# Kernel optimization log

Measured on AMD Instinct MI355X. Metric: run time of the kernel, lower is better.

## Reference

```python
"""Hybrid interleaved diffusion backbone: 4 layers alternating (A) grouped 2-D Fourier token mixing and (B) bidirectional multi-scale retention. Every branch is widened and SiLU-gated Mamba style, pre-RMSNorm'd and adaLN-modulated. Context tokens form an un-noised prefix that shares all layer weights.
Inputs: x (BATCH, SEQ, D_MODEL) latent tokens, c (BATCH, D_MODEL) conditioning vector,
ctx (BATCH, CTX_LEN, D_MODEL) context tokens, c_ctx (D_MODEL,) learned context modulation vector, plus per-layer weights.
Output: (BATCH, SEQ, D_MODEL) final-RMSNorm'd latent stream.
"""
import jax, jax.numpy as jnp
from jax import lax

D_MODEL = 1024
BATCH = 8
SEQ = 2048
DEPTH = 4

GRID_W = 64
CTX_LEN = 256
N_MIXERS = 2
EXPAND = 2
D_BRANCH = EXPAND * D_MODEL
FNET_GROUPS = 8
FNET_GROUP_DIM = D_BRANCH // FNET_GROUPS
RET_QK_DIM = 256
RET_HEADS = D_MODEL // RET_QK_DIM
RET_V_DIM = D_BRANCH // RET_HEADS
RET_CHUNK = 128
RET_IN_DIM = 2 * RET_HEADS * RET_QK_DIM + 2 * D_BRANCH
ROPE_BASE = 10000.0
EPS = 1e-6
N_FNET_LAYERS = (DEPTH + 1) // 2
N_RET_LAYERS = DEPTH // 2


def rmsnorm(x, g):
    xf = x.astype(jnp.float32)
    y = xf * lax.rsqrt(jnp.mean(xf * xf, axis=-1, keepdims=True) + EPS) * g.astype(jnp.float32)
    return y.astype(x.dtype)


def ada_params(cond, w, b):
    m = jax.nn.silu(cond) @ w + b
    return jnp.split(m, 3, axis=-1)


def fourier_mixer(h, w_in, w_out):
    b, l, _ = h.shape
    u, z = jnp.split(h @ w_in, 2, axis=-1)
    ug = u.astype(jnp.float32).reshape(b, l, FNET_GROUPS, FNET_GROUP_DIM)
    y = jnp.fft.fft2(ug, axes=(1, 3), norm='ortho').real
    y = y.reshape(b, l, D_BRANCH).astype(h.dtype)
    return (y * jax.nn.silu(z)) @ w_out


def axial_rope(t, row, col):
    half = t.shape[-1] // 2
    nf = half // 2
    freqs = ROPE_BASE ** (-jnp.arange(nf, dtype=jnp.float32) / nf)

    def rot(xp, pos):
        ang = pos[:, None] * freqs[None, :]
        cos = jnp.cos(ang)[None, :, None, :]
        sin = jnp.sin(ang)[None, :, None, :]
        x1, x2 = xp[..., :nf], xp[..., nf:]
        return jnp.concatenate([x1 * cos - x2 * sin, x1 * sin + x2 * cos], axis=-1)

    return jnp.concatenate([rot(t[..., :half], row), rot(t[..., half:], col)], axis=-1)


def ret_projections(h, w_in):
    b, l, _ = h.shape
    hq = RET_HEADS * RET_QK_DIM
    p = h @ w_in
    q, k, v, z = jnp.split(p, [hq, 2 * hq, 2 * hq + D_BRANCH], axis=-1)
    q = q.astype(jnp.float32).reshape(b, l, RET_HEADS, RET_QK_DIM)
    k = k.astype(jnp.float32).reshape(b, l, RET_HEADS, RET_QK_DIM) * (RET_QK_DIM ** -0.5)
    v = v.astype(jnp.float32).reshape(b, l, RET_HEADS, RET_V_DIM)
    return q, k, v, z


def chunk_retention(q, k, v, log_g, r0):
    b, h, l, _ = q.shape
    dv = v.shape[-1]
    n = l // RET_CHUNK
    idx = jnp.arange(RET_CHUNK, dtype=jnp.float32)
    diff = idx[:, None] - idx[None, :]
    dec_intra = jnp.where(diff[None] >= 0.0,
                          jnp.exp(jnp.maximum(diff, 0.0)[None] * log_g[:, None, None]), 0.0)
    dec_cross = jnp.exp((idx + 1.0)[None, :] * log_g[:, None])
    dec_state = jnp.exp((RET_CHUNK - 1.0 - idx)[None, :] * log_g[:, None])
    dec_chunk = jnp.exp(RET_CHUNK * log_g)[:, None, None]

    def to_chunks(t):
        return jnp.moveaxis(t.reshape(b, h, n, RET_CHUNK, t.shape[-1]), 2, 0)

    def step(r, qkv):
        qc, kc, vc = qkv
        s = jnp.einsum('bhjd,bhmd->bhjm', qc, kc) * dec_intra
        o = (jnp.einsum('bhjm,bhme->bhje', s, vc)
             + jnp.einsum('bhjd,bhde->bhje', qc, r) * dec_cross[..., None])
        r = dec_chunk * r + jnp.einsum('bhmd,bhme->bhde', kc * dec_state[..., None], vc)
        return r, o

    r, o = lax.scan(step, r0, (to_chunks(q), to_chunks(k), to_chunks(v)))
    o = jnp.moveaxis(o, 0, 2).reshape(b, h, l, dv)
    return o, r


def bi_retention(q, k, v, log_g_f, log_g_b, r0_f, r0_b):
    o_f, r_f = chunk_retention(q, k, v, log_g_f, r0_f)
    flip = lambda t: jnp.flip(t, axis=2)
    o_b, r_b = chunk_retention(flip(q), flip(k), flip(v), log_g_b, r0_b)
    return o_f + flip(o_b), r_f, r_b


def ret_output(o, z, w_out):
    b, h, l, dv = o.shape
    o = o * lax.rsqrt(jnp.mean(o * o, axis=-1, keepdims=True) + EPS)
    o = jnp.transpose(o, (0, 2, 1, 3)).reshape(b, l, h * dv).astype(z.dtype)
    return (o * jax.nn.silu(z)) @ w_out


def retention_mixer(h_lat, h_ctx, w_in, w_out, decay, row, col, need_ctx_out):
    log_g = jnp.log1p(-jnp.exp2(decay.astype(jnp.float32)))
    ql, kl, vl, zl = ret_projections(h_lat, w_in)
    qc, kc, vc, zc = ret_projections(h_ctx, w_in)
    ql = axial_rope(ql, row, col)
    kl = axial_rope(kl, row, col)
    tr = lambda t: jnp.transpose(t, (0, 2, 1, 3))
    b = h_lat.shape[0]
    zeros = jnp.zeros((b, RET_HEADS, RET_QK_DIM, RET_V_DIM), jnp.float32)
    oc, r_f, r_b = bi_retention(tr(qc), tr(kc), tr(vc), log_g[0], log_g[1], zeros, zeros)
    ol, _, _ = bi_retention(tr(ql), tr(kl), tr(vl), log_g[0], log_g[1], r_f, r_b)
    out_lat = ret_output(ol, zl, w_out)
    out_ctx = ret_output(oc, zc, w_out) if need_ctx_out else None
    return out_lat, out_ctx


def setup_inputs(seed: int = 0) -> dict:
    key = jax.random.key(seed)
    ks = jax.random.split(key, 16)
    f32 = jnp.float32
    nrm = lambda k, s: jax.random.normal(k, s, f32)
    return {
        'x': nrm(ks[0], (BATCH, SEQ, D_MODEL)),
        'c': nrm(ks[1], (BATCH, D_MODEL)),
        'ctx': nrm(ks[2], (BATCH, CTX_LEN, D_MODEL)),
        'c_ctx': nrm(ks[3], (D_MODEL,)),
        'norm_g': 1.0 + 0.02 * nrm(ks[4], (DEPTH, D_MODEL)),
        'ada_w': nrm(ks[5], (DEPTH, D_MODEL, 3 * D_MODEL)) * (0.5 * D_MODEL ** -0.5),
        'ada_b': 0.01 * nrm(ks[6], (DEPTH, 3 * D_MODEL)),
        'fnet_w_in': nrm(ks[7], (N_FNET_LAYERS, D_MODEL, 2 * D_BRANCH)) * D_MODEL ** -0.5,
        'fnet_w_out': nrm(ks[8], (N_FNET_LAYERS, D_BRANCH, D_MODEL)) * D_BRANCH ** -0.5,
        'ret_w_in': nrm(ks[9], (N_RET_LAYERS, D_MODEL, RET_IN_DIM)) * D_MODEL ** -0.5,
        'ret_w_out': nrm(ks[10], (N_RET_LAYERS, D_BRANCH, D_MODEL)) * D_BRANCH ** -0.5,
        'ret_decay': (-5.0 - jnp.arange(RET_HEADS, dtype=f32))[None, None, :]
                     + 0.1 * nrm(ks[11], (N_RET_LAYERS, 2, RET_HEADS)),
        'final_g': 1.0 + 0.02 * nrm(ks[12], (D_MODEL,)),
    }


def reference(x, c, ctx, c_ctx, norm_g, ada_w, ada_b, fnet_w_in, fnet_w_out,
              ret_w_in, ret_w_out, ret_decay, final_g):
    n_lat = x.shape[1]
    rows = n_lat // GRID_W
    pos = jnp.arange(rows * GRID_W)
    row = (pos // GRID_W).astype(jnp.float32)
    col = (pos % GRID_W).astype(jnp.float32)
    for i in range(DEPTH):
        last = i == DEPTH - 1
        sh_l, sc_l, gt_l = ada_params(c, ada_w[i], ada_b[i])
        sh_c, sc_c, gt_c = ada_params(c_ctx, ada_w[i], ada_b[i])
        hl = rmsnorm(x, norm_g[i]) * (1.0 + sc_l[:, None, :]) + sh_l[:, None, :]
        hc = rmsnorm(ctx, norm_g[i]) * (1.0 + sc_c) + sh_c
        j = i // N_MIXERS
        if i % N_MIXERS == 0:
            ol = fourier_mixer(hl, fnet_w_in[j], fnet_w_out[j])
            oc = None if last else fourier_mixer(hc, fnet_w_in[j], fnet_w_out[j])
        else:
            ol, oc = retention_mixer(hl, hc, ret_w_in[j], ret_w_out[j], ret_decay[j],
                                     row, col, not last)
        x = x + gt_l[:, None, :] * ol
        if not last:
            ctx = ctx + gt_c * oc
    return rmsnorm(x, final_g)
```

## Files before the change

### kernel.hip

```cpp
#include <hip/hip_runtime.h>
#include <cstdio>
#include <cstdint>

#ifndef MK_PER_PHASE_LAUNCH
#define MK_PER_PHASE_LAUNCH 0
#endif

#define LAS __attribute__((address_space(3)))
#define GAS __attribute__((address_space(1)))
typedef unsigned short bf16_t;
typedef short bf16x8 __attribute__((ext_vector_type(8)));
typedef float f32x4 __attribute__((ext_vector_type(4)));
typedef float f32x16 __attribute__((ext_vector_type(16)));
typedef unsigned u32x4 __attribute__((ext_vector_type(4)));
typedef unsigned u32x2 __attribute__((ext_vector_type(2)));

constexpr int DM = 1024, NB = 8, SEQ = 2048, CTXL = 256, DBR = 2048, NLAYER = 4;
constexpr int NLAT = NB * SEQ, NCTX = NB * CTXL, NTOK = NLAT + NCTX;
constexpr float EPS = 1e-6f;

constexpr size_t MiB = 1u << 20;
constexpr size_t KiB = 1024;
constexpr size_t WS_CTL = 0, CTL_ZERO_BYTES = 64 * KiB;
constexpr size_t WS_ADA = 256 * KiB;
// ... 133 lines not shown
            PG8_WAIT_L(8); PG8_BAR; PG8_WAIT_L(0); PG8_MMA(0, 0, At, B0); PG8_BAR; PG8_SCHED;
            PG8_LDB(B1, 0, 1); PG8_STAGE(PG8_SB(0, 0), b2, voffB);
            PG8_BAR; PG8_WAIT_L(0); PG8_MMA(0, 1, At, B1); PG8_BAR;
            PG8_LDA(At, 0, 1); PG8_STAGE(PG8_SA(0, 0), a2, voffA);
            PG8_BAR; PG8_WAIT_L(0); PG8_MMA(1, 0, At, B0); PG8_BAR; PG8_SCHED;
            PG8_STAGE(PG8_SB(0, 1), b2 + hstepB, voffB);
            PG8_WAIT_V(6); PG8_BAR; PG8_MMA(1, 1, At, B1); PG8_BAR;
            PG8_LDB(B0, 1, 0); PG8_SCHED; PG8_LDA(At, 1, 0); PG8_STAGE(PG8_SA(0, 1), a2 + hstepA, voffA);
            PG8_WAIT_L(8); PG8_BAR; PG8_WAIT_L(0); PG8_MMA(0, 0, At, B0); PG8_BAR; PG8_SCHED;
            PG8_LDB(B1, 1, 1); PG8_STAGE(PG8_SB(1, 0), b3, voffB);
            PG8_BAR; PG8_WAIT_L(0); PG8_MMA(0, 1, At, B1); PG8_BAR;
            PG8_LDA(At, 1, 1); PG8_STAGE(PG8_SA(1, 0), a3, voffA);
            PG8_BAR; PG8_WAIT_L(0); PG8_MMA(1, 0, At, B0); PG8_BAR; PG8_SCHED;
            PG8_STAGE(PG8_SB(1, 1), b3 + hstepB, voffB);
            PG8_WAIT_V(6); PG8_BAR; PG8_MMA(1, 1, At, B1); PG8_BAR;
            }
        }
        if constexpr (ALIGN_EPI) { if (wr == 0) PG8_BAR; }
        E(acc, cur, wr, wc, fr, fq);
        if (!has_next) break;
#pragma unroll
        for (int a = 0; a < 2; ++a)
#pragma unroll
            for (int b = 0; b < 2; ++b)
#pragma unroll
                for (int m = 0; m < 4; ++m)
#pragma unroll
                    for (int n = 0; n < 2; ++n) acc[a][b][m][n] = (f32x4){0.f, 0.f, 0.f, 0.f};
        cur = nxt; cA = nA; cB = nB; ++ui;
        if constexpr (ALIGN_EPI) { if (wr == 1) PG8_BAR; }
    }
    PG8_WAIT_V(0);
    if constexpr (!ALIGN_EPI) { if (wr == 0) PG8_BAR; }
    PG8_BAR;
#undef PG8_SA
#undef PG8_SB
#undef PG8_STAGE
#undef PG8_LDA
#undef PG8_LDB
#undef PG8_MMA
#undef PG8_WAIT_V
#undef PG8_WAIT_L
#undef PG8_BAR
#undef PG8_SCHED
}
}
using pg8::cvt_pk_bf16;
typedef const f32x4 (&AccRef)[2][2][4][2];

struct EpiSilu {
    static constexpr bool PERM = true;
    bf16_t* O; int ldc;
    __device__ __forceinline__ void operator()(AccRef acc, const pg8::Unit& u, int wr, int wc, int fr, int fq) const {
        const int row0 = u.pm * 256 + wr * 64 + fr, col0 = u.pn * 256 + wc * 32 + 8 * fq;
#pragma unroll
        for (int ai = 0; ai < 2; ++ai)
#pragma unroll
            for (int m = 0; m < 4; ++m) { bf16_t* rowp = O + (size_t)(row0 + ai * 128 + m * 16) * ldc + col0;
#pragma unroll
                for (int bj = 0; bj < 2; ++bj) { const f32x4 v0 = acc[ai][bj][m][0], v1 = acc[ai][bj][m][1]; u32x4 w;
                    w.x = cvt_pk_bf16(silu_f(v0[0]), silu_f(v0[1])); w.y = cvt_pk_bf16(silu_f(v0[2]), silu_f(v0[3]));
                    w.z = cvt_pk_bf16(silu_f(v1[0]), silu_f(v1[1])); w.w = cvt_pk_bf16(silu_f(v1[2]), silu_f(v1[3]));
                    *(u32x4*)(rowp + bj * 128) = w; } }
    }
};
struct EpiUT {
    static constexpr bool PERM = true;
    bf16_t* UTl; bf16_t* UTc;
    __device__ __forceinline__ void operator()(AccRef acc, const pg8::Unit& u, int wr, int wc, int fr, int fq) const {
        const int feat0 = u.pm * 256 + wr * 64 + fr; bf16_t* base; int L;
        if (u.pn < 64) { const int b = u.pn >> 3, l0 = (u.pn & 7) * 256; base = UTl + (size_t)b * 2048 * 2048 + l0; L = 2048; }
        else { const int b = u.pn - 64; base = UTc + (size_t)b * 2048 * 256; L = 256; }
        const int col0 = wc * 32 + 8 * fq;
#pragma unroll
        for (int ai = 0; ai < 2; ++ai)
#pragma unroll
            for (int m = 0; m < 4; ++m) { bf16_t* rowp = base + (size_t)(feat0 + ai * 128 + m * 16) * L + col0;
#pragma unroll
                for (int bj = 0; bj < 2; ++bj) { const f32x4 v0 = acc[ai][bj][m][0], v1 = acc[ai][bj][m][1]; u32x4 w;
                    w.x = cvt_pk_bf16(v0[0], v0[1]); w.y = cvt_pk_bf16(v0[2], v0[3]); w.z = cvt_pk_bf16(v1[0], v1[1]); w.w = cvt_pk_bf16(v1[2], v1[3]);
                    *(u32x4*)(rowp + bj * 128) = w; } }
    }
};
struct EpiDft {
    static constexpr bool PERM = true;
    bf16_t* Z; int L; int tok_base;
    __device__ __forceinline__ void operator()(AccRef acc, const pg8::Unit& u, int wr, int wc, int fr, int fq) const {
        const int b = u.pn >> 3, g = u.pn & 7, k0 = u.pm * 128 + wr * 64 + fr, mi0 = wc * 32 + 8 * fq;
#pragma unroll
        for (int m = 0; m < 4; ++m) {
            const int k = k0 + 16 * m; bf16_t* zrow = Z + (size_t)(tok_base + b * L + k) * 2048 + g * 256;
#pragma unroll
            for (int n = 0; n < 2; ++n) {
                const int mi = mi0 + 4 * n; const f32x4 P = acc[0][0][m][n], Q = acc[1][1][m][n];
                const u32x2 s = *(const u32x2*)(zrow + mi);
                float y0 = (mi == 0) ? P[0] : (P[0] - Q[0]);
                u32x2 o; o.x = cvt_pk_bf16(y0 * bflo(s.x), (P[1] - Q[1]) * bfhi(s.x)); o.y = cvt_pk_bf16((P[2] - Q[2]) * bflo(s.y), (P[3] - Q[3]) * bfhi(s.y));
                *(u32x2*)(zrow + mi) = o;
#pragma unroll
                for (int e = 0; e < 4; ++e) if (mi + e >= 1) { const int c = 256 - (mi + e); zrow[c] = (bf16_t)f2bf((P[e] + Q[e]) * bf1(zrow[c])); }
            }
            if (wc == 0 && fq == 0) zrow[128] = (bf16_t)f2bf(acc[0][1][m][0][0] * bf1(zrow[128]));
        }
    }
};
struct EpiResid {
    static constexpr bool PERM = false;
    const float* xin_lat; const float* xin_ctx; float* xout_lat; float* xout_ctx; const float* gate;
    __device__ __forceinline__ void operator()(AccRef acc, const pg8::Unit& u, int wr, int wc, int fr, int fq) const {
        const int row0 = u.pm * 256 + wr * 64 + fr, col0 = u.pn * 256 + wc * 32 + 4 * fq;
        const bool lat = u.pm < 64; const int r = lat ? (u.pm >> 3) : 8;
        const float* xi = lat ? xin_lat : xin_ctx - (size_t)NLAT * DM; float* xo = lat ? xout_lat : xout_ctx - (size_t)NLAT * DM;
        const float* gp = gate + r * 3072 + col0;
        f32x4 gv[2][2];
#pragma unroll
        for (int bj = 0; bj < 2; ++bj)
#pragma unroll
            for (int n = 0; n < 2; ++n) gv[bj][n] = *(const f32x4*)(gp + bj * 128 + n * 16);
#pragma unroll
        for (int ai = 0; ai < 2; ++ai)
#pragma unroll
            for (int m = 0; m < 4; ++m) { const size_t off = (size_t)(row0 + ai * 128 + m * 16) * DM + col0;
#pragma unroll
                for (int bj = 0; bj < 2; ++bj)
#pragma unroll
                    for (int n = 0; n < 2; ++n) { const f32x4 xv = *(const f32x4*)(xi + off + bj * 128 + n * 16);
                        *(f32x4*)(xo + off + bj * 128 + n * 16) = xv + gv[bj][n] * acc[ai][bj][m][n]; }
                asm volatile("" ::: "memory"); }
    }
};
struct EpiQKV {
    static constexpr bool PERM = true;
    bf16_t* Q; bf16_t* K; bf16_t* V; const float* rcos; const float* rsin;
    __device__ __forceinline__ void operator()(AccRef acc, const pg8::Unit& u, int wr, int wc, int fr, int fq) const {
        const int row0 = u.pm * 256 + wr * 64 + fr, c0 = wc * 32 + 8 * fq;
        if (u.pn >= 8) {
#pragma unroll
            for (int ai = 0; ai < 2; ++ai)
#pragma unroll
                for (int m = 0; m < 4; ++m) { bf16_t* rowp = V + (size_t)(row0 + ai * 128 + m * 16) * 2048 + (u.pn - 8) * 256 + c0;
#pragma unroll
                    for (int bj = 0; bj < 2; ++bj) { const f32x4 v0 = acc[ai][bj][m][0], v1 = acc[ai][bj][m][1]; u32x4 w;
                        w.x = cvt_pk_bf16(v0[0], v0[1]); w.y = cvt_pk_bf16(v0[2], v0[3]); w.z = cvt_pk_bf16(v1[0], v1[1]); w.w = cvt_pk_bf16(v1[2], v1[3]);
                        *(u32x4*)(rowp + bj * 128) = w; } }
            return;
        }
        const bool isk = u.pn >= 4, lat = u.pm < 64; const int h = u.pn & 3; bf16_t* dst = isk ? K : Q; const float sc = isk ? 0.0625f : 1.0f;
        const int i0 = 16 * wc + 4 * fq;
#pragma unroll
        for (int ai = 0; ai < 2; ++ai)
#pragma unroll
            for (int m = 0; m < 4; ++m) { const int row = row0 + ai * 128 + m * 16, l = row & 2047; bf16_t* rowp = dst + (size_t)row * 1024 + h * 256 + c0;
#pragma unroll
                for (int bj = 0; bj < 2; ++bj) { f32x4 x1 = acc[ai][bj][m][0], x2 = acc[ai][bj][m][1];
                    if (lat) { const int pos = bj == 0 ? (l >> 6) : (l & 63); const f32x4 cv = *(const f32x4*)(rcos + pos * 64 + i0), sv = *(const f32x4*)(rsin + pos * 64 + i0);
                        const f32x4 o1 = x1 * cv - x2 * sv, o2 = x1 * sv + x2 * cv; x1 = o1; x2 = o2; }
                    x1 = x1 * sc; x2 = x2 * sc; u32x4 w;
                    w.x = cvt_pk_bf16(x1[0], x1[1]); w.y = cvt_pk_bf16(x1[2], x1[3]); w.z = cvt_pk_bf16(x2[0], x2[1]); w.w = cvt_pk_bf16(x2[2], x2[3]);
                    *(u32x4*)(rowp + bj * 128) = w; } }
    }
};
struct EpiZGate {
    static constexpr bool PERM = true;
    const bf16_t* O; const float* rinv; bf16_t* AO;
    __device__ __forceinline__ void operator()(AccRef acc, const pg8::Unit& u, int wr, int wc, int fr, int fq) const {
        const int row0 = u.pm * 256 + wr * 64 + fr, col0 = u.pn * 256 + wc * 32 + 8 * fq, head = u.pn >> 1;
#pragma unroll
        for (int ai = 0; ai < 2; ++ai)
#pragma unroll
            for (int m = 0; m < 4; ++m) { const int row = row0 + ai * 128 + m * 16; const float rv = rinv[row * 4 + head];
#pragma unroll
                for (int bj = 0; bj < 2; ++bj) { const size_t off = (size_t)row * 2048 + col0 + bj * 128; const u32x4 o = *(const u32x4*)(O + off);
                    const f32x4 v0 = acc[ai][bj][m][0], v1 = acc[ai][bj][m][1]; u32x4 w;
                    w.x = cvt_pk_bf16(bflo(o.x) * rv * silu_f(v0[0]), bfhi(o.x) * rv * silu_f(v0[1])); w.y = cvt_pk_bf16(bflo(o.y) * rv * silu_f(v0[2]), bfhi(o.y) * rv * silu_f(v0[3]));
                    w.z = cvt_pk_bf16(bflo(o.z) * rv * silu_f(v1[0]), bfhi(o.z) * rv * silu_f(v1[1])); w.w = cvt_pk_bf16(bflo(o.w) * rv * silu_f(v1[2]), bfhi(o.w) * rv * silu_f(v1[3]));
                    *(u32x4*)(AO + off) = w; } }
    }
};

#define XB_TMO      128
#define XB_XCNT(j)  (256  + 64 * (j))
#define XB_XSUB(j)  (1280 + 64 * (j))
#define XB_XGEN(j)  (2304 + 64 * (j))
#define XB_TOP      3328
#define XB_TOPGEN   3392
// ... 106 lines not shown
    float* ADA = (float*)(ws + WS_ADA);
    const float* c = a.in[1]; const float* cctx = a.in[3]; const float* ada_w = a.in[5]; const float* ada_b = a.in[6];
    LAS float* sl = (LAS float*)F.lds;
    LAS float* part = (LAS float*)(F.lds + 36864);
    bool loaded = false;
#ifndef DBG_P0
#define DBG_P0 3
#endif
    if (DBG_P0 & 1)
    for (int u = F.vcu; u < 192; u += F.G) {
        if (!loaded) { for (int idx = tid; idx < 9 * 1024; idx += 512) { const int r = idx >> 10, k = idx & 1023; const float x = r < 8 ? c[r * 1024 + k] : cctx[k]; sl[idx] = x / (1.f + expf(-x)); } loaded = true; }
        __syncthreads();
        const int i = u / 48, n0 = (u % 48) * 64;
        float acc[9];
#pragma unroll
        for (int r = 0; r < 9; ++r) acc[r] = 0.f;
        const float* wp = ada_w + ((size_t)i * 1024 + wave * 128) * 3072 + n0 + lane;
#pragma unroll 8
        for (int kk = 0; kk < 128; ++kk) { const float wv = wp[(size_t)kk * 3072]; const int k = wave * 128 + kk;
#pragma unroll
            for (int r = 0; r < 9; ++r) acc[r] += sl[r * 1024 + k] * wv; }
#pragma unroll
        for (int r = 0; r < 9; ++r) part[(wave * 9 + r) * 64 + lane] = acc[r];
        __syncthreads();
        for (int idx = tid; idx < 576; idx += 512) { const int r = idx >> 6, l = idx & 63; float s = 0.f;
#pragma unroll
            for (int w = 0; w < 8; ++w) s += part[(w * 9 + r) * 64 + l];
            ADA[(i * 9 + r) * 3072 + n0 + l] = s + ada_b[i * 3072 + n0 + l]; }
    }
    if (!(DBG_P0 & 2)) return;
    const int gt = F.vcu * 512 + tid, NT = F.G * 512;
    float* TC = (float*)(ws + WS_TC);
    for (int idx = gt; idx < 65536; idx += NT) { const int cc = idx >> 8, p = idx & 255; float v;
        if (p < 128) v = cospif((float)((p * cc) & 255) * (1.f / 128.f));
        else if (p == 128) v = (cc & 1) ? -1.f : 1.f;
        else v = sinpif((float)(((p - 128) * cc) & 255) * (1.f / 128.f));
        TC[idx] = v * 0.0625f; }
    float* RC = (float*)(ws + WS_ROPE); float* RS = RC + 4096;
    for (int idx = gt; idx < 4096; idx += NT) { const int pos = idx >> 6, i = idx & 63; const float freq = powf(10000.0f, -(float)i / 64.0f); const float ang = (float)pos * freq;
        RC[idx] = cosf(ang); RS[idx] = sinf(ang); }
    bf16_t* CS256 = (bf16_t*)(ws + WS_CS256);
    for (int idx = gt; idx < 512 * 256; idx += NT) { const int row = idx >> 8, l = idx & 255, kt = row >> 8, hf = (row >> 7) & 1, k = kt * 128 + (row & 127);
        const float x = (float)((k * l) & 255) * (1.f / 128.f); const float v = (hf ? sinpif(x) : cospif(x)) * 0.0625f; CS256[idx] = (bf16_t)f2bf(v); }
}

__device__ __forceinline__ void norm_row(const float* xrow, const float* ng, const float* adar  , bf16_t* orow, int lane) {
    const f32x4* xr = (const f32x4*)xrow + lane;
    f32x4 v[4]; float s = 0.f;
#pragma unroll
    for (int j = 0; j < 4; ++j) { v[j] = xr[64 * j]; s += (v[j].x * v[j].x + v[j].y * v[j].y) + (v[j].z * v[j].z + v[j].w * v[j].w); }
    const float rinv = rsqrtf(wave_sum(s, lane) * (1.f / DM) + EPS);
    unsigned long long* o8 = (unsigned long long*)orow + lane;
#pragma unroll
    for (int j = 0; j < 4; ++j) { const int col = 4 * lane + 256 * j; const f32x4 g = *(const f32x4*)(ng + col), sh = *(const f32x4*)(adar + col), sc = *(const f32x4*)(adar + 1024 + col);
        const f32x4 y = v[j] * rinv * g * (sc + 1.0f) + sh;
        o8[64 * j] = (unsigned long long)pk2(y.x, y.y) | ((unsigned long long)pk2(y.z, y.w) << 32); }
}
__device__ __forceinline__ void norm_rows(Frame& F, const Args& a, int layer, bf16_t* H) {
    PHASE_IDS();
    const float* xl = layer == 0 ? a.in[0] : a.out; const float* xc = layer == 0 ? a.in[2] : (const float*)(ws + WS_XCTX);
    const float* ng = a.in[4] + layer * DM; const float* ADA = (const float*)(ws + WS_ADA) + layer * 9 * 3072;
    const int gw = F.vcu * 8 + wave, NGW = F.G * 8;
    for (int m = gw; m < NTOK; m += NGW) {
        const bool lat = m < NLAT; const int r = lat ? (m >> 11) : 8;
        const float* xrow = lat ? xl + (size_t)m * DM : xc + (size_t)(m - NLAT) * DM;
        norm_row(xrow, ng, ADA + r * 3072, H + (size_t)m * DM, lane);
    }
}
__device__ __forceinline__ void n_phase(Frame& F, const Args& a, int layer) {
    PHASE_IDS();
    const bool fourier = (layer & 1) == 0; const int j = layer >> 1;
    norm_rows(F, a, layer, (bf16_t*)(ws + (fourier ? WS_H : WS_OF)));
    LAS float* scr = (LAS float*)(F.lds + wave * 16384);
    const int gw = F.vcu * 8 + wave, NGW = F.G * 8;
    bf16_t* W1 = (bf16_t*)(ws + WS_W);
    if (fourier) {
        const float* win = a.in[7] + (size_t)j * 1024 * 4096; const float* wout = a.in[8] + (size_t)j * 2048 * 1024;
        bf16_t* WfoT = W1 + (size_t)4096 * 1024;
        for (int t = gw; t < 2048; t += NGW) fold_task(win, (const float*)(ws + WS_TC), W1, t, lane);
        for (int it = gw; it < 16 * 64; it += NGW) transpose_item<0>(win, 1024, 4096, 2048, W1 + (size_t)2048 * 1024, scr, it, 64, lane);
        for (int it = gw; it < 32 * 32; it += NGW) transpose_item<0>(wout, 2048, 1024, 0, WfoT, scr, it, 32, lane);
        bf16_t* CS = (bf16_t*)(ws + WS_CS);
        const int gt = F.vcu * 512 + tid, NT = F.G * 512;
        for (int ch = gt; ch < 4096 * 256; ch += NT) { const int row = ch >> 8, l0 = (ch & 255) * 8, kt = row >> 8, hf = (row >> 7) & 1, k = kt * 128 + (row & 127);
            unsigned w[4];
#pragma unroll
            for (int e = 0; e < 4; ++e) { float v[2];
#pragma unroll
                for (int q = 0; q < 2; ++q) { const int l = l0 + 2 * e + q; const float x = (float)((k * l) & 2047) * (1.f / 1024.f); v[q] = (hf ? sinpif(x) : cospif(x)) * 0.022097087f; }
                w[e] = pk2(v[0], v[1]); }
            *(u32x4*)(CS + (size_t)row * 2048 + l0) = (u32x4){w[0], w[1], w[2], w[3]}; }
    } else {
        const float* win = a.in[9] + (size_t)j * 1024 * 6144; const float* wout = a.in[10] + (size_t)j * 2048 * 1024;
        bf16_t* WroT = W1 + (size_t)6144 * 1024;
        for (int it = gw; it < 16 * 192; it += NGW) transpose_item<1>(win, 1024, 6144, 0, W1, scr, it, 192, lane);
        for (int it = gw; it < 32 * 32; it += NGW) transpose_item<0>(wout, 2048, 1024, 0, WroT, scr, it, 32, lane);
    }
}

__device__ __forceinline__ bf16_t* s_chunk(unsigned char* ws, int h, int rc) {
    return rc < 64 ? (bf16_t*)(ws + WS_SA) + ((size_t)(h * 64 + rc) << 14) : (bf16_t*)(ws + WS_SB) + ((size_t)(h * 80 + rc - 64) << 14);
}
struct DiagOrder { int G, c; __device__ bool next(int i, pg8::Unit& u) const { const int L = i * G + c; if (L >= 72) return false; u.pm = L; u.pn = L; return true; } };
struct EpiS {
    static constexpr bool PERM = true;
    unsigned char* ws; int h;
    __device__ __forceinline__ void operator()(AccRef acc, const pg8::Unit& u, int wr, int wc, int fr, int fq) const {
#pragma unroll
        for (int ai = 0; ai < 2; ++ai) { bf16_t* sp = s_chunk(ws, h, 2 * u.pm + ai);
#pragma unroll
            for (int m = 0; m < 4; ++m) { const f32x4 v0 = acc[ai][ai][m][0], v1 = acc[ai][ai][m][1]; u32x4 w;
                w.x = cvt_pk_bf16(v0[0], v0[1]); w.y = cvt_pk_bf16(v0[2], v0[3]); w.z = cvt_pk_bf16(v1[0], v1[1]); w.w = cvt_pk_bf16(v1[2], v1[3]);
                *(u32x4*)(sp + (wr * 64 + m * 16 + fr) * 128 + wc * 32 + 8 * fq) = w; } }
    }
};
typedef short bf16x4 __attribute__((ext_vector_type(4)));
typedef short v4i16_t __attribute__((ext_vector_type(4)));
__device__ __forceinline__ bf16x8 ldtr2(const LAS unsigned char* p0, const LAS unsigned char* p1) {
    const bf16x4 lo = __builtin_bit_cast(bf16x4, __builtin_amdgcn_ds_read_tr16_b64_v4i16((LAS v4i16_t*)p0));
    const bf16x4 hi = __builtin_bit_cast(bf16x4, __builtin_amdgcn_ds_read_tr16_b64_v4i16((LAS v4i16_t*)p1));
    return __builtin_shufflevector(lo, hi, 0, 1, 2, 3, 4, 5, 6, 7);
}
__device__ __forceinline__ int blk_perm(int rb) { return (rb & ~3) | ((rb >> 1) & 1) | ((rb & 1) << 1); }
__device__ __forceinline__ int scan_t0(int dir, int b, int s) {
    return dir == 0 ? ((s < 2) ? (NLAT + b * CTXL + s * 128) : (b * SEQ + (s - 2) * 128)) : ((s < 2) ? (NLAT + b * CTXL + (1 - s) * 128) : (b * SEQ + (17 - s) * 128));
}
__device__ __forceinline__ int scan_rc(int dir, int b, int s) {
    return dir == 0 ? ((s < 2) ? (128 + b * 2 + s) : (b * 16 + (s - 2))) : ((s < 2) ? (128 + b * 2 + (1 - s)) : (b * 16 + (17 - s)));
}
__device__ __forceinline__ u32x4 ldg16(const void* ub, unsigned voff) { return *(const GAS u32x4*)((const GAS unsigned char*)ub + voff); }
__device__ __forceinline__ void scan_load_s(u32x4 (&sf)[4], unsigned char* ws, int h, int rc, int w, int r, int q) {
    const bf16_t* ub = s_chunk(ws, h, rc) + 16 * w * 128; const unsigned vo = (unsigned)(r * 128 + 8 * q) * 2u;
#pragma unroll
    for (int ks = 0; ks < 4; ++ks) sf[ks] = ldg16(ub, vo + 64u * ks);
}
__device__ __forceinline__ void scan_load_q(u32x4 (&qf)[8], const bf16_t* Qg, int h, int t0, int w, int r, int q) {
    const bf16_t* ub = Qg + (size_t)(t0 + 16 * w) * 1024 + h * 256; const unsigned vo = (unsigned)(r * 1024 + 8 * q) * 2u;
#pragma unroll
    for (int ks = 0; ks < 8; ++ks) qf[ks] = ldg16(ub, vo + 64u * ks);
}
__device__ __forceinline__ void scan_load_kv(u32x4 (&kr)[8], u32x4 (&vr)[2], const bf16_t* Kg, const bf16_t* Vg, int h, int sl, int t0, int w, int lane, int tid) {
    const bf16_t* kb = Kg + (size_t)t0 * 1024 + h * 256 + 32 * w; const unsigned ko = (unsigned)((lane >> 2) * 1024 + 8 * (lane & 3)) * 2u;
#pragma unroll
    for (int it = 0; it < 8; ++it) kr[it] = ldg16(kb + (size_t)it * 16 * 1024, ko);
    const bf16_t* vb = Vg + (size_t)t0 * 2048 + h * 512 + sl * 64; const unsigned vo = (unsigned)((tid >> 3) * 2048 + 8 * (tid & 7)) * 2u;
#pragma unroll
    for (int i = 0; i < 2; ++i) vr[i] = ldg16(vb + (size_t)i * 64 * 2048, vo);
}
template <int DIR>
__device__ __forceinline__ void scan_step(LAS unsigned char* lds, u32x4 (&sf)[4], u32x4 (&qf)[8], u32x4 (&kr)[8], u32x4 (&vr)[2], f32x4 (&Rb)[2][4], const float (&wm)[2], float rsc, float g128,
                                          int t0, int t0n, int rcn, unsigned char* ws, int h, int sl, int w, int lane, int tid, const bf16_t* Qg, const bf16_t* Kg, const bf16_t* Vg, bf16_t* OF, float* SSP) {
    const int r = lane & 15, q = lane >> 4;
    LAS unsigned char* VI = lds + SC_V_OFF; LAS unsigned char* RT = lds + SC_RT_OFF; LAS unsigned char* KI = lds + SC_K_OFF + w * 8192;
#pragma unroll
    for (int i = 0; i < 2; ++i) { const int m = (tid >> 3) + 64 * i, e0 = 8 * (tid & 7); const float sc = wm[i]; const u32x4 v = vr[i]; u32x4 o;
        o.x = cvt_pk_bf16(bflo(v.x) * sc, bfhi(v.x) * sc); o.y = cvt_pk_bf16(bflo(v.y) * sc, bfhi(v.y) * sc); o.z = cvt_pk_bf16(bflo(v.z) * sc, bfhi(v.z) * sc); o.w = cvt_pk_bf16(bflo(v.w) * sc, bfhi(v.w) * sc);
        *(LAS u32x4*)(VI + 128 * ((e0 >> 4) * 32 + blk_perm(m >> 2)) + (m & 3) * 32 + (e0 & 15) * 2) = o; }
#pragma unroll
    for (int it = 0; it < 8; ++it) { const int m = it * 16 + (lane >> 2), dc = lane & 3;
        *(LAS u32x4*)(KI + 128 * ((dc >> 1) * 32 + blk_perm(m >> 2)) + (m & 3) * 32 + (dc & 1) * 16) = kr[it]; }
    __syncthreads();
    scan_load_kv(kr, vr, Kg, Vg, h, sl, t0n, w, lane, tid);
    const int jl = 16 * w + r;
    f32x4 O[4];
#pragma unroll
    for (int eb = 0; eb < 4; ++eb) O[eb] = (f32x4){0.f, 0.f, 0.f, 0.f};
    const LAS unsigned char* rtb = RT + r * 528 + q * 16;
#pragma unroll
    for (int ks = 0; ks < 8; ++ks) { const bf16x8 qv = __builtin_bit_cast(bf16x8, qf[ks]);
#pragma unroll
        for (int eb = 0; eb < 4; ++eb) { const bf16x8 av = *(const LAS bf16x8*)(rtb + (16 * eb * 528 + 64 * ks));
            O[eb] = __builtin_amdgcn_mfma_f32_16x16x32_bf16(av, qv, O[eb], 0, 0, 0); } }
    scan_load_q(qf, Qg, h, t0n, w, r, q);
    const int lofs = 128 * (4 * (q >> 1) + (q & 1)) + 8 * r;
    const LAS unsigned char* vtb = VI + lofs; const LAS unsigned char* ktb = KI + lofs;
#pragma unroll
    for (int ks = 0; ks < 4; ++ks) {
        bf16x8 vb[4], ka[2];
#pragma unroll
        for (int eb = 0; eb < 4; ++eb) vb[eb] = ldtr2(vtb + 128 * (eb * 32 + 8 * ks), vtb + 128 * (eb * 32 + 8 * ks + 2));
#pragma unroll
        for (int db = 0; db < 2; ++db) ka[db] = ldtr2(ktb + 128 * (db * 32 + 8 * ks), ktb + 128 * (db * 32 + 8 * ks + 2));
// ... 56 lines not shown
    scan_load_q(qf, Qg, h, scan_t0(DIR, b, 0), w, r, q);
    scan_load_kv(kr, vr, Kg, Vg, h, sl, scan_t0(DIR, b, 0), w, lane, tid);
    for (int s = 0; s < 18; ++s) {
        const int sn = (s + 1 < 18) ? s + 1 : 17;
        scan_step<DIR>(F.lds, sf, qf, kr, vr, Rb, wm, rsc, g128, scan_t0(DIR, b, s), scan_t0(DIR, b, sn), scan_rc(DIR, b, sn), ws, h, sl, w, lane, tid, Qg, Kg, Vg, OF, SSP);
    }
    __syncthreads();
}
__device__ __forceinline__ void scan_phase(Frame& F, const Args& a, int layer, int dir) {
    PHASE_IDS();
    const int j = layer >> 1; const float* dec = a.in[11] + j * 8 + dir * 4;
    for (int u = F.vcu; u < 256; u += F.G) {
        const int b = u >> 5, h = (u >> 3) & 3, sl = u & 7;
        const float lg = log1pf(-exp2f(dec[h]));
        if (dir == 0) scan_unit<0>(F, tid, ws, b, h, sl, lg, (const bf16_t*)(ws + WS_Q), (const bf16_t*)(ws + WS_K), (const bf16_t*)(ws + WS_V), (bf16_t*)(ws + WS_OF), (float*)(ws + WS_SSP));
        else scan_unit<1>(F, tid, ws, b, h, sl, lg, (const bf16_t*)(ws + WS_Q), (const bf16_t*)(ws + WS_K), (const bf16_t*)(ws + WS_V), (bf16_t*)(ws + WS_OF), (float*)(ws + WS_SSP));
    }
}
__device__ __forceinline__ void n2_phase(Frame& F, const Args& a, int layer) {
    PHASE_IDS();
    norm_rows(F, a, layer, (bf16_t*)(ws + WS_Q));
    const float* SSP = (const float*)(ws + WS_SSP); float* RINV = (float*)(ws + WS_RINV);
    const int gt = F.vcu * 512 + tid, NT = F.G * 512;
    for (int idx = gt; idx < NTOK * 4; idx += NT) { const f32x4 p0 = *(const f32x4*)(SSP + (size_t)idx * 8), p1 = *(const f32x4*)(SSP + (size_t)idx * 8 + 4);
        const float ss = ((p0.x + p0.y) + (p0.z + p0.w)) + ((p1.x + p1.y) + (p1.z + p1.w)); RINV[idx] = rsqrtf(ss * (1.f / 512.f) + EPS); }
}
__device__ __forceinline__ void final_phase(Frame& F, const Args& a) {
    PHASE_IDS();
    const float* fg = a.in[12]; const int gw = F.vcu * 8 + wave, NGW = F.G * 8;
    for (int m = gw; m < NLAT; m += NGW) {
        f32x4* xr = (f32x4*)(a.out + (size_t)m * DM) + lane;
        f32x4 v[4]; float s = 0.f;
#pragma unroll
        for (int jj = 0; jj < 4; ++jj) { v[jj] = xr[64 * jj]; s += (v[jj].x * v[jj].x + v[jj].y * v[jj].y) + (v[jj].z * v[jj].z + v[jj].w * v[jj].w); }
        const float rinv = rsqrtf(wave_sum(s, lane) * (1.f / DM) + EPS);
#pragma unroll
        for (int jj = 0; jj < 4; ++jj) { const f32x4 g = *(const f32x4*)(fg + 4 * lane + 256 * jj); xr[64 * jj] = v[jj] * rinv * g; }
    }
}

constexpr int N_PHASES = 34;
__global__ void __launch_bounds__(512, 2) trunk_fwd(Args args) {
    extern __shared__ __attribute__((aligned(16))) unsigned char lds_raw[];
    Frame F;
    F.lds = (LAS unsigned char*)lds_raw;
    F.G = gridDim.x; F.wv = __builtin_amdgcn_readfirstlane((int)threadIdx.x >> 6); { const int bx = blockIdx.x; F.vcu = (F.G % 8 == 0) ? (bx % 8) * (F.G / 8) + bx / 8 : bx; }
    F.ws = args.ws;
    volatile LAS unsigned* MISC = (volatile LAS unsigned*)(F.lds + MISC_OFF);
    for (int u = threadIdx.x; u < 128; u += 512) MISC[u] = 0u;
    __syncthreads();
    const int lo = args.ph_lo, hi = args.ph_hi;
    XcdBarrier bar; bar.bar = (unsigned*)(args.ws + WS_CTL) + 4096; bar.x = 0; bar.st = nullptr;
    const bool multi = (hi - lo) > 1;
    if (multi) bar = xcd_barrier_post((unsigned*)(args.ws + WS_CTL) + 4096, MISC + 8);
#ifndef KINDS
#define KINDS 0xFFFF
#endif
#define KON(b) (((KINDS) >> (b)) & 1)
#ifndef REPK
#define REPK 0
#endif
#define NREP(b) ((((REPK) >> (b)) & 1) ? 2 : 1)
#define IN(k) (lo <= (k) && (k) < hi)
#define SEAM(k) do { if (multi && (k) + 1 < hi) xcd_barrier(bar); } while (0)
    const int bx = (int)blockIdx.x, G = F.G;
    if (KON(0) && IN(0)) { p0_phase(F, args); SEAM(0); }
    for (int layer = 0; layer < NLAYER; ++layer) {
        const int pb = 1 + 8 * layer; const bool fourier = (layer & 1) == 0;
        unsigned char* ws = launder_ptr(args.ws);
        const float* ADAg = (const float*)(ws + WS_ADA) + layer * 9 * 3072 + 2048;
        const float* xin_lat = layer == 0 ? args.in[0] : args.out; const float* xin_ctx = layer == 0 ? args.in[2] : (const float*)(ws + WS_XCTX);
        const EpiResid ER{xin_lat, xin_ctx, args.out, (float*)(ws + WS_XCTX), ADAg};
        if (KON(1) && IN(pb)) { for (int rep = 0; rep < NREP(1); ++rep) { n_phase(F, args, layer); SEAM(pb); } }
        if (fourier) {
            bf16_t* W1 = (bf16_t*)(ws + WS_W);
            if (KON(2) && IN(pb + 1)) for (int rep = 0; rep < NREP(2); ++rep) {
                { pg8::Gemm g{(const bf16_t*)(ws + WS_H), W1 + (size_t)2048 * 1024, 1024, 1024, 1024}; pg8::TileOrder S; S.init(72, 8, G, bx);
                  EpiSilu E{(bf16_t*)(ws + WS_Z), 2048}; pg8::gemm_phase(F.lds, F.wv, g, S, E); }
                { pg8::Gemm g{W1, (const bf16_t*)(ws + WS_H), 1024, 1024, 1024}; pg8::TileOrder S; S.init(8, 72, G, (bx + 64) % G);
                  EpiUT E{(bf16_t*)(ws + WS_UTL), (bf16_t*)(ws + WS_UTC)}; pg8::gemm_phase(F.lds, F.wv, g, S, E); }
                SEAM(pb + 1);
            }
            if (KON(3) && IN(pb + 2)) {
                { pg8::Gemm g{(const bf16_t*)(ws + WS_CS), (const bf16_t*)(ws + WS_UTL), 2048, 2048, 2048}; pg8::TileOrder S; S.init(16, 64, G, bx);
                  EpiDft E{(bf16_t*)(ws + WS_Z), 2048, 0}; pg8::gemm_phase(F.lds, F.wv, g, S, E); }
                { pg8::Gemm g{(const bf16_t*)(ws + WS_CS256), (const bf16_t*)(ws + WS_UTC), 256, 256, 256}; pg8::TileOrder S; S.init(2, 64, G, bx);
                  EpiDft E{(bf16_t*)(ws + WS_Z), 256, NLAT}; pg8::gemm_phase(F.lds, F.wv, g, S, E); }
                SEAM(pb + 2);
            }
            if (KON(4) && IN(pb + 3)) {
                pg8::Gemm g{(const bf16_t*)(ws + WS_Z), W1 + (size_t)4096 * 1024, 2048, 2048, 2048}; pg8::TileOrder S; S.init(72, 4, G, bx);
                pg8::gemm_phase(F.lds, F.wv, g, S, ER);
                SEAM(pb + 3);
            }
        } else {
            bf16_t* W1 = (bf16_t*)(ws + WS_W);
            if (KON(5) && IN(pb + 1)) for (int rep = 0; rep < NREP(5); ++rep) {
                pg8::Gemm g{(const bf16_t*)(ws + WS_OF), W1, 1024, 1024, 1024}; pg8::TileOrder S; S.init(72, 16, G, bx);
                EpiQKV E{(bf16_t*)(ws + WS_Q), (bf16_t*)(ws + WS_K), (bf16_t*)(ws + WS_V), (const float*)(ws + WS_ROPE), (const float*)(ws + WS_ROPE) + 4096};
                pg8::gemm_phase(F.lds, F.wv, g, S, E);
                SEAM(pb + 1);
            }
            if (KON(6) && IN(pb + 2)) {
                for (int h = 0; h < 4; ++h) { pg8::Gemm g{(const bf16_t*)(ws + WS_Q) + h * 256, (const bf16_t*)(ws + WS_K) + h * 256, 1024, 1024, 256}; DiagOrder S{G, (bx + 64 * h) % G};
                    EpiS E{ws, h}; pg8::gemm_phase(F.lds, F.wv, g, S, E); }
                if (multi) xcd_barrier(bar);
                for (int rep = 0; rep < NREP(6); ++rep) { scan_phase(F, args, layer, 0); SEAM(pb + 2); }
            }
            if (KON(6) && IN(pb + 3)) { scan_phase(F, args, layer, 1); SEAM(pb + 3); }
            if (KON(7) && IN(pb + 4)) for (int rep = 0; rep < NREP(7); ++rep) { n2_phase(F, args, layer); SEAM(pb + 4); }
            if (KON(8) && IN(pb + 5)) for (int rep = 0; rep < NREP(8); ++rep) {
                pg8::Gemm g{(const bf16_t*)(ws + WS_Q), W1 + (size_t)4096 * 1024, 1024, 1024, 1024}; pg8::TileOrder S; S.init(72, 8, G, bx);
                EpiZGate E{(const bf16_t*)(ws + WS_OF), (const float*)(ws + WS_RINV), (bf16_t*)(ws + WS_V)};
                pg8::gemm_phase(F.lds, F.wv, g, S, E);
                SEAM(pb + 5);
            }
            if (KON(9) && IN(pb + 6)) {
                pg8::Gemm g{(const bf16_t*)(ws + WS_V), W1 + (size_t)6144 * 1024, 2048, 2048, 2048}; pg8::TileOrder S; S.init(72, 4, G, bx);
                pg8::gemm_phase(F.lds, F.wv, g, S, ER);
                SEAM(pb + 6);
            }
        }
    }
    if (KON(10) && IN(33)) final_phase(F, args);
#undef IN
#undef SEAM
}

static bool phase_used(int p) {
    if (p == 0 || p == 33) return true;
    const int layer = (p - 1) / 8, k = (p - 1) % 8;
    return (layer & 1) == 0 ? (k <= 3) : (k <= 6);
}
extern "C" void kernel_launch(void* const* d_in, const int* in_sizes, int n_in, void* d_out, int out_size, void* d_ws, size_t ws_size, hipStream_t stream) {
    static int grid = 0;
    if (grid == 0) {
        if (n_in != 13 || out_size != NLAT * DM || ws_size < WS_END) { fprintf(stderr, "kernel_launch: unexpected problem (n_in %d, out %d, ws %zu)\n", n_in, out_size, ws_size); grid = -1; return; }
        int dev = 0, cus = 0;
        if (hipGetDevice(&dev) != hipSuccess || hipDeviceGetAttribute(&cus, hipDeviceAttributeMultiprocessorCount, dev) != hipSuccess) { grid = -1; return; }
        if (hipFuncSetAttribute((const void*)trunk_fwd, hipFuncAttributeMaxDynamicSharedMemorySize, LDS_BYTES) != hipSuccess) { fprintf(stderr, "kernel_launch: hipFuncSetAttribute failed\n"); grid = -1; return; }
        (void)hipGetLastError();
        grid = cus;
    }
    if (grid < 0) return;
    if (hipMemsetAsync((char*)d_ws + WS_CTL, 0, CTL_ZERO_BYTES, stream) != hipSuccess) return;
    Args a{};
    for (int i = 0; i < 13; ++i) a.in[i] = (const float*)d_in[i];
    a.out = (float*)d_out; a.ws = (unsigned char*)d_ws;
#if MK_PER_PHASE_LAUNCH
#ifndef DBG_MAXPH
#define DBG_MAXPH 99
#endif
    for (int p = 0; p < N_PHASES; ++p) { if (!phase_used(p)) continue; if (p > DBG_MAXPH && p != 33) continue; a.ph_lo = p; a.ph_hi = p + 1; hipLaunchKernelGGL(trunk_fwd, dim3(grid), dim3(512), LDS_BYTES, stream, a); }
#else
    a.ph_lo = 0; a.ph_hi = N_PHASES;
    hipLaunchKernelGGL(trunk_fwd, dim3(grid), dim3(512), LDS_BYTES, stream, a);
#endif
}
```

Before: 2.694 ms.

## Fold length-2048 DFT by real-input symmetry to halve the sequence-axis GEMM

Result: faster. 2.469 ms (-8.3%).

```diff
diff --git a/kernel.hip b/kernel.hip
--- a/kernel.hip
+++ b/kernel.hip
@@ -239,25 +239,42 @@
                     *(u32x4*)(rowp + bj * 128) = w; } }
     }
 };
-struct EpiDft {
+__device__ __forceinline__ void dft_row_out(bf16_t* zrow, int mi0, const float (&d)[8], const float (&mr)[8]) {
+    const u32x4 zd = *(const u32x4*)(zrow + mi0); const u32x4 zm = *(const u32x4*)(zrow + 248 - mi0);
+    u32x4 o; o.x = cvt_pk_bf16(d[0] * bflo(zd.x), d[1] * bfhi(zd.x)); o.y = cvt_pk_bf16(d[2] * bflo(zd.y), d[3] * bfhi(zd.y));
+    o.z = cvt_pk_bf16(d[4] * bflo(zd.z), d[5] * bfhi(zd.z)); o.w = cvt_pk_bf16(d[6] * bflo(zd.w), d[7] * bfhi(zd.w));
+    *(u32x4*)(zrow + mi0) = o;
+    bf16_t* mp = zrow + 248 - mi0;
+    mp[1] = (bf16_t)f2bf(mr[7] * bfhi(zm.x));
+    *(unsigned*)(mp + 2) = cvt_pk_bf16(mr[6] * bflo(zm.y), mr[5] * bfhi(zm.y));
+    u32x2 w; w.x = cvt_pk_bf16(mr[4] * bflo(zm.z), mr[3] * bfhi(zm.z)); w.y = cvt_pk_bf16(mr[2] * bflo(zm.w), mr[1] * bfhi(zm.w));
+    *(u32x2*)(mp + 4) = w;
+    if (mi0 >= 8) mp[8] = (bf16_t)f2bf(mr[0] * bf1(mp[8]));
+}
+template <bool FOLD> struct EpiDft {
     static constexpr bool PERM = true;
-    bf16_t* Z; int L; int tok_base;
+    bf16_t* Z; int L; int tok_base; const float* AH;
     __device__ __forceinline__ void operator()(AccRef acc, const pg8::Unit& u, int wr, int wc, int fr, int fq) const {
         const int b = u.pn >> 3, g = u.pn & 7, k0 = u.pm * 128 + wr * 64 + fr, mi0 = wc * 32 + 8 * fq;
+        f32x4 ah[2] = {(f32x4){0.f, 0.f, 0.f, 0.f}, (f32x4){0.f, 0.f, 0.f, 0.f}}; float ahn = 0.f;
+        if (FOLD) { const float* ap = AH + (size_t)b * 2048 + g * 256; ah[0] = *(const f32x4*)(ap + mi0) * 0.022097087f; ah[1] = *(const f32x4*)(ap + mi0 + 4) * 0.022097087f; ahn = ap[128] * 0.022097087f; }
 #pragma unroll
         for (int m = 0; m < 4; ++m) {
             const int k = k0 + 16 * m; bf16_t* zrow = Z + (size_t)(tok_base + b * L + k) * 2048 + g * 256;
-#pragma unroll
-            for (int n = 0; n < 2; ++n) {
-                const int mi = mi0 + 4 * n; const f32x4 P = acc[0][0][m][n], Q = acc[1][1][m][n];
-                const u32x2 s = *(const u32x2*)(zrow + mi);
-                float y0 = (mi == 0) ? P[0] : (P[0] - Q[0]);
-                u32x2 o; o.x = cvt_pk_bf16(y0 * bflo(s.x), (P[1] - Q[1]) * bfhi(s.x)); o.y = cvt_pk_bf16((P[2] - Q[2]) * bflo(s.y), (P[3] - Q[3]) * bfhi(s.y));
-                *(u32x2*)(zrow + mi) = o;
-#pragma unroll
-                for (int e = 0; e < 4; ++e) if (mi + e >= 1) { const int c = 256 - (mi + e); zrow[c] = (bf16_t)f2bf((P[e] + Q[e]) * bf1(zrow[c])); }
-            }
-            if (wc == 0 && fq == 0) zrow[128] = (bf16_t)f2bf(acc[0][1][m][0][0] * bf1(zrow[128]));
+            bf16_t* zmir = Z + (size_t)(tok_base + b * L + (L - k)) * 2048 + g * 256;
+            const float sg = (k & 1) ? -1.f : 1.f;
+            float dm[8], sm[8];
+#pragma unroll
+            for (int n = 0; n < 2; ++n) { f32x4 P = acc[0][0][m][n]; const f32x4 Q = acc[1][1][m][n]; if (FOLD) P = P + ah[n] * sg;
+#pragma unroll
+                for (int e = 0; e < 4; ++e) { dm[4 * n + e] = P[e] - Q[e]; sm[4 * n + e] = P[e] + Q[e]; }
+                if (n == 0 && mi0 == 0) { dm[0] = P[0]; sm[0] = P[0]; } }
+            dft_row_out(zrow, mi0, dm, sm);
+            if (FOLD && k >= 1) dft_row_out(zmir, mi0, sm, dm);
+            if (wc == 0 && fq == 0) { const float yn = acc[0][1][m][0][0] + (FOLD ? ahn * sg : 0.f);
+                zrow[128] = (bf16_t)f2bf(yn * bf1(zrow[128]));
+                if (FOLD && k >= 1) zmir[128] = (bf16_t)f2bf(yn * bf1(zmir[128])); }
+            asm volatile("" ::: "memory");
         }
     }
 };
@@ -530,14 +547,14 @@
         for (int it = gw; it < 32 * 32; it += NGW) transpose_item<0>(wout, 2048, 1024, 0, WfoT, scr, it, 32, lane);
         bf16_t* CS = (bf16_t*)(ws + WS_CS);
         const int gt = F.vcu * 512 + tid, NT = F.G * 512;
-        for (int ch = gt; ch < 4096 * 256; ch += NT) { const int row = ch >> 8, l0 = (ch & 255) * 8, kt = row >> 8, hf = (row >> 7) & 1, k = kt * 128 + (row & 127);
+        for (int ch = gt; ch < 2048 * 128; ch += NT) { const int row = ch >> 7, l0 = (ch & 127) * 8, kt = row >> 8, hf = (row >> 7) & 1, k = kt * 128 + (row & 127);
             unsigned w[4];
 #pragma unroll
             for (int e = 0; e < 4; ++e) { float v[2];
 #pragma unroll
                 for (int q = 0; q < 2; ++q) { const int l = l0 + 2 * e + q; const float x = (float)((k * l) & 2047) * (1.f / 1024.f); v[q] = (hf ? sinpif(x) : cospif(x)) * 0.022097087f; }
                 w[e] = pk2(v[0], v[1]); }
-            *(u32x4*)(CS + (size_t)row * 2048 + l0) = (u32x4){w[0], w[1], w[2], w[3]}; }
+            *(u32x4*)(CS + (size_t)row * 1024 + l0) = (u32x4){w[0], w[1], w[2], w[3]}; }
     } else {
         const float* win = a.in[9] + (size_t)j * 1024 * 6144; const float* wout = a.in[10] + (size_t)j * 2048 * 1024;
         bf16_t* WroT = W1 + (size_t)6144 * 1024;
@@ -546,6 +563,49 @@
     }
 }
 
+__device__ __forceinline__ void fold_phase(Frame& F) {
+    PHASE_IDS();
+    const bf16_t* UT = (const bf16_t*)(ws + WS_UTL); bf16_t* UTF = (bf16_t*)(ws + WS_H); float* AH = (float*)(ws + WS_RINV);
+    LAS bf16_t* scr = (LAS bf16_t*)(F.lds + wave * 4096);
+    const int gw = F.vcu * 8 + wave, NGW = F.G * 8;
+    for (int row = gw; row < 8 * 2048; row += NGW) {
+        const GAS u32x4* src = (const GAS u32x4*)(UT + (size_t)row * 2048);
+        u32x4 v[4];
+#pragma unroll
+        for (int i = 0; i < 4; ++i) v[i] = src[lane + 64 * i];
+#pragma unroll
+        for (int i = 0; i < 4; ++i) *(LAS u32x4*)(scr + 8 * (lane + 64 * i)) = v[i];
+        LDS_WAIT(); asm volatile("" ::: "memory");
+        const float sg = ((row & 255) <= 128) ? 1.f : -1.f;
+        const int l0 = 16 * lane; unsigned o[8];
+#pragma unroll
+        for (int i = 0; i < 8; ++i) { float y[2];
+#pragma unroll
+            for (int q = 0; q < 2; ++q) { const int l = l0 + 2 * i + q; const float a = bf1(scr[l]); const float m = (l == 0) ? 0.f : bf1(scr[2048 - (l == 0 ? 1 : l)]); y[q] = a + sg * m; }
+            o[i] = pk2(y[0], y[1]); }
+        GAS u32x4* dst = (GAS u32x4*)(UTF + (size_t)row * 1024 + l0);
+        dst[0] = (u32x4){o[0], o[1], o[2], o[3]}; dst[1] = (u32x4){o[4], o[5], o[6], o[7]};
+        if (lane == 0) AH[row] = bf1(scr[1024]);
+        LDS_WAIT(); asm volatile("" ::: "memory");
+    }
+}
+__device__ __forceinline__ void nyq_row_phase(Frame& F) {
+    PHASE_IDS();
+    const bf16_t* UTF = (const bf16_t*)(ws + WS_H); const float* AH = (const float*)(ws + WS_RINV); bf16_t* Z = (bf16_t*)(ws + WS_Z);
+    const int gw = F.vcu * 8 + wave, NGW = F.G * 8;
+    for (int t = gw; t < 64 * 129; t += NGW) {
+        const int bg = t / 129, mt = t - bg * 129, b = bg >> 3, g = bg & 7; const int row = b * 2048 + g * 256 + mt;
+        const GAS u32x4* src = (const GAS u32x4*)(UTF + (size_t)row * 1024);
+        float s = 0.f;
+#pragma unroll
+        for (int i = 0; i < 2; ++i) { const u32x4 v = src[lane + 64 * i]; s += (bflo(v.x) - bfhi(v.x)) + (bflo(v.y) - bfhi(v.y)) + (bflo(v.z) - bfhi(v.z)) + (bflo(v.w) - bfhi(v.w)); }
+        s = wave_sum(s, lane);
+        const float y = (s + AH[row]) * 0.022097087f;
+        bf16_t* zrow = Z + (size_t)(b * 2048 + 1024) * 2048 + g * 256;
+        if (lane == 0) zrow[mt] = (bf16_t)f2bf(y * bf1(zrow[mt]));
+        if (lane == 1 && mt >= 1 && mt <= 127) zrow[256 - mt] = (bf16_t)f2bf(y * bf1(zrow[256 - mt]));
+    }
+}
 __device__ __forceinline__ bf16_t* s_chunk(unsigned char* ws, int h, int rc) {
     return rc < 64 ? (bf16_t*)(ws + WS_SA) + ((size_t)(h * 64 + rc) << 14) : (bf16_t*)(ws + WS_SB) + ((size_t)(h * 80 + rc - 64) << 14);
 }
@@ -768,10 +828,13 @@
                 SEAM(pb + 1);
             }
             if (KON(3) && IN(pb + 2)) {
-                { pg8::Gemm g{(const bf16_t*)(ws + WS_CS), (const bf16_t*)(ws + WS_UTL), 2048, 2048, 2048}; pg8::TileOrder S; S.init(16, 64, G, bx);
-                  EpiDft E{(bf16_t*)(ws + WS_Z), 2048, 0}; pg8::gemm_phase(F.lds, F.wv, g, S, E); }
+                fold_phase(F);
+                if (multi) xcd_barrier(bar);
+                { pg8::Gemm g{(const bf16_t*)(ws + WS_CS), (const bf16_t*)(ws + WS_H), 1024, 1024, 1024}; pg8::TileOrder S; S.init(8, 64, G, bx);
+                  EpiDft<true> E{(bf16_t*)(ws + WS_Z), 2048, 0, (const float*)(ws + WS_RINV)}; pg8::gemm_phase(F.lds, F.wv, g, S, E); }
                 { pg8::Gemm g{(const bf16_t*)(ws + WS_CS256), (const bf16_t*)(ws + WS_UTC), 256, 256, 256}; pg8::TileOrder S; S.init(2, 64, G, bx);
-                  EpiDft E{(bf16_t*)(ws + WS_Z), 256, NLAT}; pg8::gemm_phase(F.lds, F.wv, g, S, E); }
+                  EpiDft<false> E{(bf16_t*)(ws + WS_Z), 256, NLAT, nullptr}; pg8::gemm_phase(F.lds, F.wv, g, S, E); }
+                nyq_row_phase(F);
                 SEAM(pb + 2);
             }
             if (KON(4) && IN(pb + 3)) {
```
